# Kernel tuning notes

Hardware: AMD Instinct MI355X
Metric: run time of the kernel (lower is better)

Reference implementation:

```python
import jax
import jax.numpy as jnp
from jax import lax

D_MODEL = 1024
BATCH = 8
SEQ = 4096
DEPTH = 4

CTX_LEN = 256
GRID_W = 64
N_MIXERS = 2
N_NA_LAYERS = (DEPTH + N_MIXERS - 1) // N_MIXERS
N_LRU_LAYERS = DEPTH // N_MIXERS
N_HEADS = 16
HEAD_DIM = D_MODEL // N_HEADS
WIN_ROWS = 8
WIN_COLS = 16
Q_BLOCK_W = 16
K_BLOCK_W = Q_BLOCK_W + WIN_COLS
D_RNN = D_MODEL
LRU_BLOCKS = 16
LRU_BLOCK_W = D_RNN // LRU_BLOCKS
LRU_CONV_W = 4
LRU_C = 8.0
D_FF = 3 * D_MODEL
FFN_CONV_W = 3
N_MODS = 6
EPS = 1e-6


def rms_norm(t, gain):
    tf = t.astype(jnp.float32)
    y = tf * lax.rsqrt(jnp.mean(tf * tf, axis=-1, keepdims=True) + EPS)
    return (y * gain.astype(jnp.float32)).astype(t.dtype)


def modulate(t, gain, shift, scale):
    return rms_norm(t, gain) * (1.0 + scale[:, None, :]) + shift[:, None, :]


def depthwise_conv_centred(t, w, b):
    width, length = w.shape[0], t.shape[1]
    left = width // 2
    tp = jnp.pad(t, ((0, 0), (left, width - 1 - left), (0, 0)))
    y = b + tp[:, 0:length] * w[0]
    for k in range(1, width):
        y = y + tp[:, k:k + length] * w[k]
    return y


def neighbourhood_attention(q, k, v, kc, vc, rpb):
    B, S, H, Dh = q.shape
    rows = S // GRID_W
    wr = min(WIN_ROWS, rows)
    n_cb = GRID_W // Q_BLOCK_W
    scale = Dh ** -0.5
    qg = q.reshape(B, rows, GRID_W, H, Dh)
    kg = k.reshape(B, rows, GRID_W, H, Dh)
    vg = v.reshape(B, rows, GRID_W, H, Dh)
    n_lat = wr * K_BLOCK_W

    def attend_block(idx):
        r = idx // n_cb
        q0 = (idx % n_cb) * Q_BLOCK_W
        rs = jnp.clip(r - WIN_ROWS // 2, 0, rows - wr)
        ks = jnp.clip(q0 - WIN_COLS // 2, 0, GRID_W - K_BLOCK_W)
        qb = lax.dynamic_slice(qg, (0, r, q0, 0, 0), (B, 1, Q_BLOCK_W, H, Dh))[:, 0]
        kb = lax.dynamic_slice(kg, (0, rs, ks, 0, 0), (B, wr, K_BLOCK_W, H, Dh)).reshape(B, n_lat, H, Dh)
        vb = lax.dynamic_slice(vg, (0, rs, ks, 0, 0), (B, wr, K_BLOCK_W, H, Dh)).reshape(B, n_lat, H, Dh)
        q_col = q0 + jnp.arange(Q_BLOCK_W)
        win_start = jnp.clip(q_col - WIN_COLS // 2, 0, GRID_W - WIN_COLS)
        k_col = ks + jnp.arange(K_BLOCK_W)
        col_ok = (k_col[None, :] >= win_start[:, None]) & (k_col[None, :] < win_start[:, None] + WIN_COLS)
        mask = jnp.broadcast_to(col_ok[:, None, :], (Q_BLOCK_W, wr, K_BLOCK_W)).reshape(Q_BLOCK_W, n_lat)
        d_row = rs + jnp.arange(wr) - r + (WIN_ROWS - 1)
        d_col = jnp.clip(k_col[None, :] - q_col[:, None] + (WIN_COLS - 1), 0, 2 * WIN_COLS - 2)
        bias = rpb[:, d_row[None, :, None], d_col[:, None, :]].reshape(H, Q_BLOCK_W, n_lat)
        s_lat = jnp.einsum('bqhd,bkhd->bhqk', qb, kb).astype(jnp.float32) * scale + bias.astype(jnp.float32)[None]
        s_lat = jnp.where(mask[None, None], s_lat, -jnp.inf)
        s_ctx = jnp.einsum('bqhd,bkhd->bhqk', qb, kc).astype(jnp.float32) * scale
        p = jax.nn.softmax(jnp.concatenate([s_lat, s_ctx], axis=-1), axis=-1).astype(v.dtype)
        return (jnp.einsum('bhqk,bkhd->bqhd', p[..., :n_lat], vb)
                + jnp.einsum('bhqk,bkhd->bqhd', p[..., n_lat:], vc))

    out = lax.map(attend_block, jnp.arange(rows * n_cb))
    out = out.reshape(rows, n_cb, B, Q_BLOCK_W, H, Dh).transpose(2, 0, 1, 3, 4, 5)
    return out.reshape(B, S, H * Dh)


def context_attention(qc, kc, vc):
    s = jnp.einsum('bqhd,bkhd->bhqk', qc, kc).astype(jnp.float32) * (qc.shape[-1] ** -0.5)
    p = jax.nn.softmax(s, axis=-1).astype(vc.dtype)
    o = jnp.einsum('bhqk,bkhd->bqhd', p, vc)
    return o.reshape(qc.shape[0], qc.shape[1], -1)


def na_mixer(h, hc, w_qkv, q_gain, k_gain, rpb, w_out, with_ctx):
    B, S, D = h.shape
    qkv = (h @ w_qkv).reshape(B, S, 3, N_HEADS, HEAD_DIM)
    q = rms_norm(qkv[:, :, 0], q_gain)
    k = rms_norm(qkv[:, :, 1], k_gain)
    v = qkv[:, :, 2]
    C = hc.shape[1]
    if with_ctx:
        qkv_c = (hc @ w_qkv).reshape(B, C, 3, N_HEADS, HEAD_DIM)
        qc = rms_norm(qkv_c[:, :, 0], q_gain)
        kc = rms_norm(qkv_c[:, :, 1], k_gain)
        vc = qkv_c[:, :, 2]
    else:
        kv_c = (hc @ w_qkv[:, D:]).reshape(B, C, 2, N_HEADS, HEAD_DIM)
        kc = rms_norm(kv_c[:, :, 0], k_gain)
        vc = kv_c[:, :, 1]
    y = neighbourhood_attention(q, k, v, kc, vc, rpb) @ w_out
    yc = context_attention(qc, kc, vc) @ w_out if with_ctx else None
    return y, yc


def block_diag_linear(t, w, b):
    tb = t.reshape(t.shape[:-1] + (LRU_BLOCKS, LRU_BLOCK_W))
    return jnp.einsum('blnd,nde->blne', tb, w).reshape(t.shape) + b


def _lru_combine(left, right):
    a_l, b_l = left
    a_r, b_r = right
    return a_l * a_r, a_r * b_l + b_r


def rglru(xr, wa, ba, wx, bx, lam, h0, reverse):
    xf = xr.astype(jnp.float32)
    r = jax.nn.sigmoid(block_diag_linear(xf, wa.astype(jnp.float32), ba.astype(jnp.float32)))
    i = jax.nn.sigmoid(block_diag_linear(xf, wx.astype(jnp.float32), bx.astype(jnp.float32)))
    log_a = -LRU_C * r * jax.nn.softplus(-lam.astype(jnp.float32))
    a = jnp.exp(log_a)
    b = jnp.sqrt(-jnp.expm1(2.0 * log_a)) * (i * xf)
    if h0 is not None:
        first = -1 if reverse else 0
        b = b.at[:, first].add(a[:, first] * h0.astype(jnp.float32))
    _, hs = lax.associative_scan(_lru_combine, (a, b), axis=1, reverse=reverse)
    return hs.astype(xr.dtype)


def lru_mixer(h, hc, w_in, conv_w, conv_b, ga_w, ga_b, gx_w, gx_b, lam, w_out, with_ctx):
    gate, rec = jnp.split(h @ w_in, 2, axis=-1)
    xr = depthwise_conv_centred(rec, conv_w, conv_b)
    if with_ctx:
        gate_c, rec_c = jnp.split(hc @ w_in, 2, axis=-1)
    else:
        rec_c = hc @ w_in[:, D_RNN:]
    xr_c = depthwise_conv_centred(rec_c, conv_w, conv_b)
    hs_c_f = rglru(xr_c, ga_w[0], ga_b[0], gx_w[0], gx_b[0], lam[0], None, False)
    hs_f = rglru(xr, ga_w[0], ga_b[0], gx_w[0], gx_b[0], lam[0], hs_c_f[:, -1], False)
    hs_c_b = rglru(xr_c, ga_w[1], ga_b[1], gx_w[1], gx_b[1], lam[1], None, True)
    hs_b = rglru(xr, ga_w[1], ga_b[1], gx_w[1], gx_b[1], lam[1], hs_c_b[:, 0], True)
    y = ((hs_f + hs_b) * jax.nn.gelu(gate, approximate=True)) @ w_out
    yc = ((hs_c_f + hs_c_b) * jax.nn.gelu(gate_c, approximate=True)) @ w_out if with_ctx else None
    return y, yc


def conv_ffn(t, w_up, conv_w, conv_b, w_down):
    u = depthwise_conv_centred(t @ w_up, conv_w, conv_b)
    val, gate = jnp.split(u, 2, axis=-1)
    return (val * jax.nn.silu(gate)) @ w_down


def setup_inputs(seed: int = 0) -> dict:
    key = jax.random.key(seed)
    ks = jax.random.split(key, 32)
    f32 = jnp.float32

    def nrm(k, shape, scale):
        return jax.random.normal(k, shape, f32) * scale

    L, NA, NL = DEPTH, N_NA_LAYERS, N_LRU_LAYERS
    u = jax.random.uniform(ks[20], (NL, 2, D_RNN), f32, 0.9, 0.999)
    a_base = u ** (1.0 / LRU_C)
    lam = jnp.log(a_base) - jnp.log1p(-a_base)
    return {
        'x': nrm(ks[0], (BATCH, SEQ, D_MODEL), 1.0),
        'c': nrm(ks[1], (BATCH, D_MODEL), 1.0),
        'ctx': nrm(ks[2], (BATCH, CTX_LEN, D_MODEL), 1.0),
        'c_ctx': nrm(ks[3], (D_MODEL,), 1.0),
        'ada_w': nrm(ks[4], (L, D_MODEL, N_MODS * D_MODEL), 0.5 * D_MODEL ** -0.5),
        'ada_b': nrm(ks[5], (L, N_MODS * D_MODEL), 0.02),
        'norm_mix': 1.0 + nrm(ks[6], (L, D_MODEL), 0.02),
        'norm_ffn': 1.0 + nrm(ks[7], (L, D_MODEL), 0.02),
        'na_w_qkv': nrm(ks[8], (NA, D_MODEL, 3 * D_MODEL), D_MODEL ** -0.5),
        'na_q_gain': 1.0 + nrm(ks[9], (NA, HEAD_DIM), 0.02),
        'na_k_gain': 1.0 + nrm(ks[10], (NA, HEAD_DIM), 0.02),
        'na_rpb': nrm(ks[11], (NA, N_HEADS, 2 * WIN_ROWS - 1, 2 * WIN_COLS - 1), 0.5),
        'na_w_out': nrm(ks[12], (NA, D_MODEL, D_MODEL), D_MODEL ** -0.5),
        'lru_w_in': nrm(ks[13], (NL, D_MODEL, 2 * D_RNN), D_MODEL ** -0.5),
        'lru_conv_w': nrm(ks[14], (NL, LRU_CONV_W, D_RNN), LRU_CONV_W ** -0.5),
        'lru_conv_b': nrm(ks[15], (NL, D_RNN), 0.02),
        'lru_ga_w': nrm(ks[16], (NL, 2, LRU_BLOCKS, LRU_BLOCK_W, LRU_BLOCK_W), LRU_BLOCK_W ** -0.5),
        'lru_ga_b': nrm(ks[17], (NL, 2, D_RNN), 0.02),
        'lru_gx_w': nrm(ks[18], (NL, 2, LRU_BLOCKS, LRU_BLOCK_W, LRU_BLOCK_W), LRU_BLOCK_W ** -0.5),
        'lru_gx_b': nrm(ks[19], (NL, 2, D_RNN), 0.02),
        'lru_lambda': lam,
        'lru_w_out': nrm(ks[21], (NL, D_RNN, D_MODEL), D_RNN ** -0.5),
        'ffn_w_up': nrm(ks[22], (L, D_MODEL, 2 * D_FF), D_MODEL ** -0.5),
        'ffn_conv_w': nrm(ks[23], (L, FFN_CONV_W, 2 * D_FF), FFN_CONV_W ** -0.5),
        'ffn_conv_b': nrm(ks[24], (L, 2 * D_FF), 0.02),
        'ffn_w_down': nrm(ks[25], (L, D_FF, D_MODEL), D_FF ** -0.5),
    }


def reference(x, c, ctx, c_ctx, ada_w, ada_b, norm_mix, norm_ffn,
              na_w_qkv, na_q_gain, na_k_gain, na_rpb, na_w_out,
              lru_w_in, lru_conv_w, lru_conv_b, lru_ga_w, lru_ga_b,
              lru_gx_w, lru_gx_b, lru_lambda, lru_w_out,
              ffn_w_up, ffn_conv_w, ffn_conv_b, ffn_w_down):
    s_lat = jax.nn.silu(c)
    s_ctx = jax.nn.silu(c_ctx)[None]
    for i in range(DEPTH):
        last = i == DEPTH - 1
        j = i // N_MIXERS
        sh1, sc1, g1, sh2, sc2, g2 = jnp.split(s_lat @ ada_w[i] + ada_b[i], N_MODS, axis=-1)
        csh1, csc1, cg1, csh2, csc2, cg2 = jnp.split(s_ctx @ ada_w[i] + ada_b[i], N_MODS, axis=-1)
        h = modulate(x, norm_mix[i], sh1, sc1)
        hc = modulate(ctx, norm_mix[i], csh1, csc1)
        if i % N_MIXERS == 0:
            y, yc = na_mixer(h, hc, na_w_qkv[j], na_q_gain[j], na_k_gain[j], na_rpb[j],
                             na_w_out[j], not last)
        else:
            y, yc = lru_mixer(h, hc, lru_w_in[j], lru_conv_w[j], lru_conv_b[j],
                              lru_ga_w[j], lru_ga_b[j], lru_gx_w[j], lru_gx_b[j],
                              lru_lambda[j], lru_w_out[j], not last)
        x = x + g1[:, None] * y
        h = modulate(x, norm_ffn[i], sh2, sc2)
        x = x + g2[:, None] * conv_ffn(h, ffn_w_up[i], ffn_conv_w[i], ffn_conv_b[i], ffn_w_down[i])
        if not last:
            ctx = ctx + cg1[:, None] * yc
            hc = modulate(ctx, norm_ffn[i], csh2, csc2)
            ctx = ctx + cg2[:, None] * conv_ffn(hc, ffn_w_up[i], ffn_conv_w[i], ffn_conv_b[i], ffn_w_down[i])
    return x
```

## Files before the change

### kernel.hip

```cpp
#include <hip/hip_runtime.h>
#include <hip/hip_cooperative_groups.h>
#include <cstdio>
#include <cstdint>
namespace cg = cooperative_groups;
__device__ __forceinline__ int opaque_tid() { int t; asm volatile("v_mov_b32 %0, %1" : "=v"(t) : "v"((int)threadIdx.x)); return t; }
__device__ __forceinline__ int opaque_bid() { int t; asm volatile("s_mov_b32 %0, %1" : "=s"(t) : "s"((int)blockIdx.x)); return t; }
#define LAS __attribute__((address_space(3)))
namespace pg8 {
#define PG8_LAS __attribute__((address_space(3)))
typedef unsigned short bf16_t;
typedef short bf16x8 __attribute__((ext_vector_type(8)));
typedef float f32x4 __attribute__((ext_vector_type(4)));
typedef unsigned u32x4 __attribute__((ext_vector_type(4)));
constexpr int BM = 256, BK = 64, HALF = 128, HTB = HALF * BK * 2  , STAGE_BYTES = 8 * HTB, NXCD = 8, WGM = 8;

__host__ __device__ __forceinline__ int lds_byte(int r, int c) { const int st = (r >> 4) * 2 + (c >> 5), rr = r & 15, cc = c & 31, ob = rr * 64 + cc * 2; return st * 1024 + (ob ^ (((ob >> 9) & 1) << 5)); }
__host__ __device__ __forceinline__ void stage_rc(int b, int& R, int& C) { const int st = b / 1024, sb = b % 1024, swz = sb ^ (((sb >> 9) & 1) << 5); R = (st >> 1) * 16 + swz / 64; C = (st & 1) * 32 + (swz % 64) / 2; }
__host__ __device__ __forceinline__ int perm32(int rho) { const int n = rho >> 4, i = rho & 15; return 8 * (i >> 2) + 4 * n + (i & 3); }

struct Unit { int pm, pn, kc; };
struct Gemm { const bf16_t* A; const bf16_t* Bt; int M, N, K; int a_step_rows; int ldk; };

struct StaticOrder {
    int nM, nN, nwg, G, c;
// ... 165 lines not shown
            __builtin_amdgcn_fence(__ATOMIC_ACQUIRE, "agent");
            xb_add(&bar[XB_XGEN(b.x)], 1u);
            asm volatile("s_waitcnt vmcnt(0)" ::: "memory");
        } else {
            XB_SPIN(xb_ld(&bar[XB_XGEN(b.x)]) == gen, bar);
            __builtin_amdgcn_fence(__ATOMIC_ACQUIRE, "agent");
            asm volatile("s_waitcnt vmcnt(0)" ::: "memory");
        }
    }
    __syncthreads();
}


using pg8::bf16_t; using pg8::bf16x8; using pg8::f32x4; using pg8::u32x4;
typedef float f32x16 __attribute__((ext_vector_type(16)));
typedef unsigned u32x2 __attribute__((ext_vector_type(2)));

constexpr int DM = 1024, NB = 8, SEQ = 4096, CTXL = 256, ML = NB * SEQ, MC = NB * CTXL, MT = ML + MC, NH = 16, HD = 64, DFF = 3072;
constexpr int NCHUNK = 34;
constexpr float EPSN = 1e-6f;
constexpr size_t MiB = (size_t)1 << 20, MEL = (size_t)1 << 20;
constexpr size_t WS_MODS = 0, WS_SUM = 1 * MiB, WS_BAR = 8 * MiB, WS_BDW = 9 * MiB, WS_CTXR = 10 * MiB, WS_WB = 18 * MiB, WS_HN = 118 * MiB, WS_R = 186 * MiB, WS_PART = (186 + 272) * MiB, WS_END = 510 * MiB;
constexpr size_t R_Q = 0, R_K = (size_t)MT * DM, R_VT = 2 * (size_t)MT * DM;
constexpr size_t R_GATE = 0, R_REC = (size_t)MT * DM, R_XR = 2 * (size_t)MT * DM, R_YP = 3 * (size_t)MT * DM;
constexpr size_t R_U = 0, R_G = 0;
constexpr int LDS_BYTES = 147456;

enum { OP_PRO = 0, OP_NORM, OP_GQK, OP_GST, OP_GRES, OP_ATTN, OP_LCONV, OP_LRUA, OP_LRUC, OP_FCONV, OP_GUP };
#ifndef DUP_MASK
#define DUP_MASK 0
#endif
#define DUPE(op, i, arg) DUPE_(((DUP_MASK >> op) & 1), op, i, arg)
#define DUPE_(c, op, i, arg) DUPE__(c, op, i, arg)
#define DUPE__(c, op, i, arg) DUPE_##c(op, i, arg)
#define DUPE_0(op, i, arg)
#define DUPE_1(op, i, arg) {op, i, arg, 0},
#if DUP_MASK & 2
#define DN(i, a) {OP_NORM, i, a, 0},
#else
#define DN(i, a)
#endif
#if DUP_MASK & 4
#define DQK(i) {OP_GQK, i, 0, 0},
#else
#define DQK(i)
#endif
#if DUP_MASK & 8
#define DST(i, a) {OP_GST, i, a, 0},
#else
#define DST(i, a)
#endif
#if DUP_MASK & 32
#define DAT(i) {OP_ATTN, i, 1, 0},
#else
#define DAT(i)
#endif
#if DUP_MASK & 64
#define DLC(i) {OP_LCONV, i, 0, 0},
#else
#define DLC(i)
#endif
#if DUP_MASK & 128
#define DLA(i) {OP_LRUA, i, 0, 0},
#else
#define DLA(i)
#endif
#if DUP_MASK & 256
#define DLCC(i) {OP_LRUC, i, 0, 0},
#else
#define DLCC(i)
#endif
#if DUP_MASK & 1024
#define DUP_(i) {OP_GUP, i, 0, 0},
#else
#define DUP_(i)
#endif
#if DUP_MASK & 1
#define DPRO {OP_PRO, 0, 0, 0},
#else
#define DPRO
#endif
#define FFN_OPS(i) DN(i, 1) {OP_NORM, i, 1, 1}, DUP_(i) {OP_GUP, i, 0, 1}, {OP_GRES, i, 2, 1}
#define NA_OPS(i) DN(i, 0) {OP_NORM, i, 0, 1}, DQK(i) {OP_GQK, i, 0, 0}, DST(i, 0) {OP_GST, i, 0, 1}, DAT(i) {OP_ATTN, i, 0, 1}, {OP_GRES, i, 0, 1}, FFN_OPS(i)
#define LRU_OPS(i) DN(i, 0) {OP_NORM, i, 0, 1}, DST(i, 1) {OP_GST, i, 1, 1}, DLC(i) {OP_LCONV, i, 0, 1}, DLA(i) {OP_LRUA, i, 0, 1}, DLCC(i) {OP_LRUC, i, 0, 1}, {OP_GRES, i, 0, 1}, FFN_OPS(i)
#define PROG_INIT { DPRO {OP_PRO, 0, 0, 1}, NA_OPS(0), LRU_OPS(1), NA_OPS(2), LRU_OPS(3) }
__device__ const int PROG[][4] = PROG_INIT;
static const int HOSTPROG[][4] = PROG_INIT;
constexpr int NPROG = (int)(sizeof(HOSTPROG) / sizeof(HOSTPROG[0]));

struct Args { const float* in[26]; float* out; unsigned char* ws; int pc_lo, pc_hi; };

__device__ __forceinline__ unsigned f2bf(float f) { unsigned u = __float_as_uint(f); return (u + 0x7fffu + ((u >> 16) & 1u)) >> 16; }
__device__ __forceinline__ unsigned pk2(float lo, float hi) { return f2bf(lo) | (f2bf(hi) << 16); }
__device__ __forceinline__ float bflo(unsigned w) { return __uint_as_float(w << 16); }
__device__ __forceinline__ float bfhi(unsigned w) { return __uint_as_float(w & 0xffff0000u); }
__device__ __forceinline__ float wave_sum(float v) {
#pragma unroll
    for (int o = 1; o < 64; o <<= 1) v += __shfl_xor(v, o);
    return v;
}
__device__ __forceinline__ float fexp(float x) { return __builtin_amdgcn_exp2f(x * 1.4426950408889634f); }
__device__ __forceinline__ float sigmoidf_(float x) { return __builtin_amdgcn_rcpf(1.0f + __builtin_amdgcn_exp2f(x * -1.4426950408889634f)); }
__device__ __forceinline__ f32x16 mfma32(bf16x8 a, bf16x8 b, f32x16 c) { return __builtin_amdgcn_mfma_f32_32x32x16_bf16(a, b, c, 0, 0, 0); }
__device__ __forceinline__ f32x4 mfma16(bf16x8 a, bf16x8 b, f32x4 c) { return __builtin_amdgcn_mfma_f32_16x16x32_bf16(a, b, c, 0, 0, 0); }

struct EpiStore {
    static constexpr bool PERM = true, AFTER_DRAIN = false;
    bf16_t* O; int ldc; int split_cols; size_t split_stride;
    __device__ __forceinline__ void operator()(const f32x4 (&acc)[2][2][4][2], const pg8::Unit& u, int wr, int wc, int fr, int fq) const {
        const int row0 = u.pm * 256 + wr * 64 + fr; int colt = u.pn * 256; bf16_t* base = O;
        if (split_cols) { const int t = colt / split_cols; base += (size_t)t * split_stride; colt -= t * split_cols; }
        const int col0 = colt + wc * 32 + 8 * fq;
#pragma unroll
        for (int ai = 0; ai < 2; ++ai)
#pragma unroll
            for (int m = 0; m < 4; ++m) { bf16_t* rowp = base + (size_t)(row0 + ai * 128 + m * 16) * ldc + col0;
#pragma unroll
                for (int bj = 0; bj < 2; ++bj) { const f32x4 v0 = acc[ai][bj][m][0], v1 = acc[ai][bj][m][1];
                    u32x4 w; w.x = pg8::cvt_pk_bf16(v0[0], v0[1]); w.y = pg8::cvt_pk_bf16(v0[2], v0[3]); w.z = pg8::cvt_pk_bf16(v1[0], v1[1]); w.w = pg8::cvt_pk_bf16(v1[2], v1[3]);
                    *(u32x4*)(rowp + bj * 128) = w; } }
    }
};
struct EpiQK {
    static constexpr bool PERM = true, AFTER_DRAIN = false;
    bf16_t* Q; bf16_t* K; const float* qg; const float* kg;
    __device__ __forceinline__ void operator()(const f32x4 (&acc)[2][2][4][2], const pg8::Unit& u, int wr, int wc, int fr, int fq) const {
        const int row0 = u.pm * 256 + wr * 64 + fr; const bool isk = u.pn >= 4;
        bf16_t* base = (isk ? K : Q) + (u.pn & 3) * 256 + 64 * wc + 8 * fq;
        const float* g = isk ? kg : qg; const float sc = isk ? 1.0f : 0.125f;
        f32x4 gv[2][2];
#pragma unroll
        for (int bj = 0; bj < 2; ++bj)
#pragma unroll
            for (int n = 0; n < 2; ++n) gv[bj][n] = *(const f32x4*)(g + 32 * bj + 8 * fq + 4 * n) * sc;
#pragma unroll
        for (int ai = 0; ai < 2; ++ai)
#pragma unroll
            for (int m = 0; m < 4; ++m) {
                float ss = 0.f;
#pragma unroll
                for (int bj = 0; bj < 2; ++bj)
#pragma unroll
                    for (int n = 0; n < 2; ++n) { const f32x4 x = acc[ai][bj][m][n]; ss += (x[0] * x[0] + x[1] * x[1]) + (x[2] * x[2] + x[3] * x[3]); }
                ss += __shfl_xor(ss, 16); ss += __shfl_xor(ss, 32);
                const float rs = __builtin_amdgcn_rsqf(ss * (1.0f / 64.0f) + EPSN);
                bf16_t* rowp = base + (size_t)(row0 + ai * 128 + m * 16) * DM;
#pragma unroll
                for (int bj = 0; bj < 2; ++bj) { const f32x4 v0 = acc[ai][bj][m][0] * rs * gv[bj][0], v1 = acc[ai][bj][m][1] * rs * gv[bj][1];
                    u32x4 w; w.x = pg8::cvt_pk_bf16(v0[0], v0[1]); w.y = pg8::cvt_pk_bf16(v0[2], v0[3]); w.z = pg8::cvt_pk_bf16(v1[0], v1[1]); w.w = pg8::cvt_pk_bf16(v1[2], v1[3]);
                    *(u32x4*)(rowp + 32 * bj) = w; }
            }
    }
};
struct EpiRes {
    static constexpr bool PERM = false, AFTER_DRAIN = false;
    const float* in_lat; const float* in_ctx; float* out_lat; float* out_ctx; const float* gate; int row_off;
    __device__ __forceinline__ void operator()(const f32x4 (&acc)[2][2][4][2], const pg8::Unit& u, int wr, int wc, int fr, int fq) const {
        const int R0 = row_off + u.pm * 256;
        const float* inp; float* outp; int bidx;
        if (R0 < ML) { bidx = R0 >> 12; inp = in_lat + (size_t)R0 * DM; outp = out_lat + (size_t)R0 * DM; }
        else { bidx = 8; inp = in_ctx + (size_t)(R0 - ML) * DM; outp = out_ctx + (size_t)(R0 - ML) * DM; }
        const int col0 = u.pn * 256 + wc * 32 + 4 * fq;
        const float* gp = gate + (size_t)bidx * 6144 + col0;
        f32x4 gv[2][2];
#pragma unroll
        for (int bj = 0; bj < 2; ++bj)
#pragma unroll
// ... 457 lines not shown
    for (int jj = 0; jj < 8; ++jj) { I0[jj] = (8 * hh + jj == e) ? (short)0x3F80 : (short)0; I1[jj] = (16 + 8 * hh + jj == e) ? (short)0x3F80 : (short)0; }
    const bool first = (hh == DIR);
    const int chcol = n * 64 + half * 32;
    const float spm = -8.0f * 1.4426950408889634f * sp;
#pragma unroll
    for (int tt = 0; tt < 4; ++tt) {
        const int tile = DIR == 0 ? tt : 3 - tt; const int trow = row0 + tile * 32;
        const bf16_t* ap = XR + (size_t)(trow + tau) * DM + n * 64 + 8 * hh;
        bf16x8 A[4];
#pragma unroll
        for (int kk = 0; kk < 4; ++kk) A[kk] = *(const bf16x8*)(ap + 16 * kk);
        f32x16 ar, ai, xv;
#pragma unroll
        for (int r = 0; r < 16; ++r) { ar[r] = 0.f; ai[r] = 0.f; xv[r] = 0.f; }
#pragma unroll
        for (int kk = 0; kk < 4; ++kk) { ar = mfma32(A[kk], Br[kk], ar); ai = mfma32(A[kk], Bi[kk], ai); }
        const bf16x8 Ax0 = half ? A[2] : A[0], Ax1 = half ? A[3] : A[1];
        xv = mfma32(Ax0, I0, xv); xv = mfma32(Ax1, I1, xv);
        f32x16 av, bv;
#pragma unroll
        for (int r = 0; r < 16; ++r) {
            const float rg = sigmoidf_(ar[r] + bias_r), ig = sigmoidf_(ai[r] + bias_i);
            const float aa = __builtin_amdgcn_exp2f(rg * spm);
            av[r] = aa; bv[r] = __builtin_amdgcn_sqrtf(fmaxf(1.0f - aa * aa, 0.f)) * ig * xv[r];
        }
        float Hl = 0.f, Pl = 1.f;
#pragma unroll
        for (int rr = 0; rr < 16; ++rr) { const int r = DIR == 0 ? rr : 15 - rr; Hl = av[r] * Hl + bv[r]; Pl *= av[r]; }
        const float val = Hl + Pl * hcar, got = __shfl_xor(val, 32);
        const float start = first ? hcar : got;
        float endv;
        f32x16 hs;
        if (APPLY) {
            float hcur = start;
#pragma unroll
            for (int rr = 0; rr < 16; ++rr) { const int r = DIR == 0 ? rr : 15 - rr; hcur = av[r] * hcur + bv[r]; hs[r] = hcur; }
            endv = hcur;
        } else { endv = Hl + Pl * start; }
        const float got2 = __shfl_xor(endv, 32);
        hcar = first ? got2 : endv;
        if (!APPLY) ptot *= Pl * __shfl_xor(Pl, 32);
        if (APPLY) {
            if (DIR == 0) {
#pragma unroll
                for (int r2 = 0; r2 < 8; ++r2) hsf[tile][r2] = pk2(hs[2 * r2], hs[2 * r2 + 1]);
            }
            else {
                const bf16_t* gp = GATE + (size_t)(trow + tau) * DM + chcol + 8 * hh;
                const bf16x8 G0 = *(const bf16x8*)gp, G1 = *(const bf16x8*)(gp + 16);
                f32x16 gv;
#pragma unroll
                for (int r = 0; r < 16; ++r) gv[r] = 0.f;
                gv = mfma32(G0, I0, gv); gv = mfma32(G1, I1, gv);
                bf16_t* yp = YP + (size_t)(trow + 16 * hh) * DM + chcol + e;
#pragma unroll
                for (int r = 0; r < 16; ++r) { const float x = gv[r], u2 = 1.5957691216f * (x + 0.044715f * x * x * x);
                    const float hf = (r & 1) ? bfhi(hsf[tile][r >> 1]) : bflo(hsf[tile][r >> 1]);
                    const float y = (hf + hs[r]) * x * sigmoidf_(u2);
                    yp[(size_t)r * DM] = (bf16_t)f2bf(y); }
            }
        }
    }
}
template <bool APPLY>
__device__ __forceinline__ void lru_phase(const bf16_t* XR, const bf16_t* GATE, bf16_t* YP, const bf16_t* bdw_j, const float* ga_b, const float* gx_b, const float* lam, float* SUM,
                                          int lane, int gw, int NGW) {
    for (int task = gw; task < NB * NCHUNK * 32; task += NGW) {
        const int n2 = task & 31, c = (task >> 5) % NCHUNK, b = task / (32 * NCHUNK);
        const int row0 = c < 2 ? ML + b * CTXL + c * 128 : b * SEQ + (c - 2) * 128;
        const int n = n2 >> 1, half = n2 & 1, ch = n2 * 32 + (lane & 31);
        unsigned hsf[4][8];
#pragma unroll
        for (int dir = 0; dir < 2; ++dir) {
            const float bias_r = ga_b[dir * DM + ch], bias_i = gx_b[dir * DM + ch];
            const float sp = log1pf(__expf(-lam[dir * DM + ch]));
            const int p = dir == 0 ? c : (c < 2 ? 1 - c : 35 - c);
            float* sump = SUM + ((size_t)(dir * NB + b) * NCHUNK) * DM * 2 + (size_t)ch * 2;
            float hcar = 0.f, ptot = 1.f;
            if (APPLY) { for (int pp = 0; pp < p; ++pp) { const float2 ph = *(const float2*)(sump + (size_t)pp * DM * 2); hcar = ph.x * hcar + ph.y; } }
            if (dir == 0) lru_sweep<0, APPLY>(XR, GATE, YP, bdw_j, bias_r, bias_i, sp, row0, n, half, lane, hcar, ptot, hsf);
            else lru_sweep<1, APPLY>(XR, GATE, YP, bdw_j + 2 * 16 * 4096, bias_r, bias_i, sp, row0, n, half, lane, hcar, ptot, hsf);
            if (!APPLY) { if (lane < 32) *(float2*)(sump + (size_t)p * DM * 2) = make_float2(ptot, hcar); }
        }
    }
}

__device__ __forceinline__ void fconv_phase(const bf16_t* U, bf16_t* Gb, const float* cw, const float* cbias, int rbeg, int nrows, int tid, int G) {
    const int total = nrows * 384;
#pragma unroll 1
    for (int it = opaque_bid() * 512 + tid; it < total; it += G * 512) { asm volatile("" : "+v"(it));
        const int r = it / 384, ch = (it % 384) * 8, row = rbeg + r;
        int pos, len; if (row < ML) { pos = row & (SEQ - 1); len = SEQ; } else { pos = (row - ML) & (CTXL - 1); len = CTXL; }
        float va[8], ga[8];
        { const f32x4 b0 = *(const f32x4*)(cbias + ch), b1 = *(const f32x4*)(cbias + ch + 4), c0 = *(const f32x4*)(cbias + DFF + ch), c1 = *(const f32x4*)(cbias + DFF + ch + 4);
#pragma unroll
          for (int e = 0; e < 4; ++e) { va[e] = b0[e]; va[4 + e] = b1[e]; ga[e] = c0[e]; ga[4 + e] = c1[e]; } }
#pragma unroll
        for (int k = 0; k < 3; ++k) { const int t = pos + k - 1;
            if (t >= 0 && t < len) {
                const bf16_t* up = U + (size_t)(r + k - 1) * 6144 + ch;
                const u32x4 v = *(const u32x4*)up, gq = *(const u32x4*)(up + DFF);
                const float* wp = cw + (size_t)k * 6144 + ch;
                const f32x4 w0 = *(const f32x4*)wp, w1 = *(const f32x4*)(wp + 4), x0 = *(const f32x4*)(wp + DFF), x1 = *(const f32x4*)(wp + DFF + 4);
                va[0] += w0[0] * bflo(v.x); va[1] += w0[1] * bfhi(v.x); va[2] += w0[2] * bflo(v.y); va[3] += w0[3] * bfhi(v.y);
                va[4] += w1[0] * bflo(v.z); va[5] += w1[1] * bfhi(v.z); va[6] += w1[2] * bflo(v.w); va[7] += w1[3] * bfhi(v.w);
                ga[0] += x0[0] * bflo(gq.x); ga[1] += x0[1] * bfhi(gq.x); ga[2] += x0[2] * bflo(gq.y); ga[3] += x0[3] * bfhi(gq.y);
                ga[4] += x1[0] * bflo(gq.z); ga[5] += x1[1] * bfhi(gq.z); ga[6] += x1[2] * bflo(gq.w); ga[7] += x1[3] * bfhi(gq.w);
            } }
        float o[8];
#pragma unroll
        for (int e = 0; e < 8; ++e) o[e] = va[e] * ga[e] * sigmoidf_(ga[e]);
        u32x4 w; w.x = pk2(o[0], o[1]); w.y = pk2(o[2], o[3]); w.z = pk2(o[4], o[5]); w.w = pk2(o[6], o[7]);
        *(u32x4*)(Gb + (size_t)r * DFF + ch) = w;
    }
}

template <int OP>
__device__ __forceinline__ void run_op(const Args& a, LAS unsigned char* lds, const int li, const int arg, const int rep) {
    const int tid = opaque_tid(), lane = tid & 63, wave = __builtin_amdgcn_readfirstlane(tid >> 6), G = gridDim.x;
    const int gw = opaque_bid() * 8 + wave, NGW = G * 8;
    unsigned char* ws = a.ws;
    float* MODS = (float*)(ws + WS_MODS);
    float* SUM = (float*)(ws + WS_SUM);
    bf16_t* BDW = (bf16_t*)(ws + WS_BDW);
    float* CTXR = (float*)(ws + WS_CTXR);
    bf16_t* WB = (bf16_t*)(ws + WS_WB);
    bf16_t* HN = (bf16_t*)(ws + WS_HN);
    bf16_t* RR = (bf16_t*)(ws + WS_R);
    const int j = li >> 1;
    const float* mods_l = MODS + (size_t)li * 9 * 6144;
    if constexpr (OP == OP_PRO) {
        prologue(a, lds, tid, lane, wave, G);
    } else if constexpr (OP == OP_NORM) {
        const bool first = (li == 0 && arg == 0);
        const float* gain = (arg ? a.in[7] : a.in[6]) + (size_t)li * DM;
        const int nrows = (arg == 1 && li == 3) ? ML : MT;
        const int npart = first ? 0 : (arg == 1 ? (li == 3 ? 0 : 4) : 6);
        const float* pgate = arg == 1 ? mods_l + 8 * 6144 + 2 * DM : MODS + (size_t)(li - 1) * 9 * 6144 + 8 * 6144 + 5 * DM;
        norm_phase(first ? a.in[0] : a.out, CTXR, HN, gain, mods_l, arg * 3, nrows, lane, gw, NGW, CTXR, (const float*)(ws + WS_PART), npart, pgate);
    } else if constexpr (OP == OP_GQK) {
        pg8::Gemm g{HN, WB + (size_t)j * 4 * MEL, MT, 2048, DM, 0, 0};
        pg8::StaticOrder S; S.init(g.M, g.N, G, opaque_bid());
        EpiQK E{RR + R_Q, RR + R_K, a.in[9] + j * HD, a.in[10] + j * HD};
        pg8::gemm_phase<EpiQK, pg8::StaticOrder>(lds, g, S, E);
    } else if constexpr (OP == OP_GST) {
        pg8::Gemm g; EpiStore E; int c = opaque_bid();
        if (arg == 0) { g = pg8::Gemm{WB + (size_t)j * 4 * MEL + 2 * MEL, HN, DM, MT, DM, 0, 0}; E = EpiStore{RR + R_VT, MT, 0, 0}; c = (c + G - (64 % G)) % G; }
        else if (arg == 1) { g = pg8::Gemm{HN, WB + 8 * MEL + (size_t)j * 3 * MEL, MT, 2048, DM, 0, 0}; E = EpiStore{RR + R_GATE, DM, DM, (size_t)MT * DM}; }
        else { const int rbeg = arg == 2 ? 0 : 16384, nrows = arg == 2 ? 16384 : (li == 3 ? 16384 : 18432);
            g = pg8::Gemm{HN + (size_t)rbeg * DM, WB + 14 * MEL + (size_t)li * 9 * MEL, nrows, 6144, DM, 0, 0}; E = EpiStore{RR + R_U, 6144, 0, 0}; }
        pg8::StaticOrder S; S.init(g.M, g.N, G, c);
        pg8::gemm_phase<EpiStore, pg8::StaticOrder>(lds, g, S, E);
    } else if constexpr (OP == OP_GRES) {
        pg8::Gemm g; EpiRes E;
        const bool l0 = (li == 0 && arg == 0);
        E.in_lat = l0 ? a.in[0] : a.out; E.in_ctx = CTXR; E.out_lat = a.out; E.out_ctx = CTXR; E.row_off = 0;
        const bf16_t* Ap; const bf16_t* Bp; int Kd, gidx;
        if (arg == 0) { gidx = 2; Kd = DM;
            if (li & 1) { Ap = RR + R_YP; Bp = WB + 8 * MEL + (size_t)j * 3 * MEL + 2 * MEL; } else { Ap = RR + R_Q; Bp = WB + (size_t)j * 4 * MEL + 3 * MEL; }
        } else { gidx = 5; Kd = DFF; Ap = RR + R_G; Bp = WB + 14 * MEL + (size_t)li * 9 * MEL + 6 * MEL; }
        E.gate = mods_l + gidx * DM;
        g = pg8::Gemm{Ap, Bp, ML, DM, Kd, 0, 0};
        pg8::StaticOrder S; S.init(g.M, g.N, G, opaque_bid());
        pg8::gemm_phase<EpiRes, pg8::StaticOrder>(lds, g, S, E);
        if (li != 3) {
            const int nkc = Kd == DFF ? 6 : 4;
            pg8::Gemm g2{Ap, Bp, MT, DM, Kd / nkc, 0, Kd};
            CtxSplitOrder S2{nkc, G, opaque_bid(), ML / 256};
            EpiPart E2{(float*)(ws + WS_PART)};
            pg8::gemm_phase<EpiPart, CtxSplitOrder>(lds, g2, S2, E2);
        }
    } else if constexpr (OP == OP_GUP) {
        pg8::Gemm g{HN - DM, WB + 14 * MEL + (size_t)li * 9 * MEL, 138 * 256, 6144, DM, 254, 0};
        pg8::StaticOrder S; S.init(g.M, g.N, G, opaque_bid());
        EpiUpConv E{RR + R_G, a.in[23] + (size_t)li * 3 * 6144, a.in[24] + (size_t)li * 6144, (LAS float*)(lds + 132096)};
        pg8::gemm_phase<EpiUpConv, pg8::StaticOrder>(lds, g, S, E);
    } else if constexpr (OP == OP_ATTN) {
        attn_phase(RR + R_Q, rep ? RR + R_YP : RR + R_Q, RR + R_K, RR + R_VT, a.in[11] + (size_t)j * NH * 465, lds, tid, lane, wave, G);
    } else if constexpr (OP == OP_LCONV) {
        lconv_phase(RR + R_REC, RR + R_XR, a.in[14] + (size_t)j * 4 * DM, a.in[15] + (size_t)j * DM, tid, G);
    } else if constexpr (OP == OP_LRUA) {
        lru_phase<false>(RR + R_XR, RR + R_GATE, RR + R_YP, BDW + (size_t)j * 4 * 16 * 4096, a.in[17] + (size_t)j * 2 * DM, a.in[19] + (size_t)j * 2 * DM, a.in[20] + (size_t)j * 2 * DM, SUM, lane, gw, NGW);
    } else if constexpr (OP == OP_LRUC) {
        lru_phase<true>(RR + R_XR, RR + R_GATE, RR + R_YP, BDW + (size_t)j * 4 * 16 * 4096, a.in[17] + (size_t)j * 2 * DM, a.in[19] + (size_t)j * 2 * DM, a.in[20] + (size_t)j * 2 * DM, SUM, lane, gw, NGW);
    } else if constexpr (OP == OP_FCONV) {
        const int rbeg = arg == 2 ? 0 : 16384, nrows = arg == 2 ? 16384 : (li == 3 ? 16384 : 18432);
        fconv_phase(RR + R_U, RR + R_G, a.in[23] + (size_t)li * 3 * 6144, a.in[24] + (size_t)li * 6144, rbeg, nrows, tid, G);
    }
}

#ifdef MULTI_LAUNCH
template <int OP> __global__ void __launch_bounds__(512, 2) op_kernel(Args a, int li, int arg) {
    extern __shared__ __attribute__((aligned(16))) unsigned char lds_raw[];
    run_op<OP>(a, (LAS unsigned char*)lds_raw, li, arg, 0);
}
template <int OP> static void launch_op(const Args& a, int li, int arg, int grid, hipStream_t stream) {
    static bool attr = false;
    if (!attr) { (void)hipFuncSetAttribute((const void*)op_kernel<OP>, hipFuncAttributeMaxDynamicSharedMemorySize, LDS_BYTES); attr = true; }
    hipLaunchKernelGGL(op_kernel<OP>, dim3(grid), dim3(512), LDS_BYTES, stream, a, li, arg);
}
#else
__global__ void __launch_bounds__(512, 2) fwd_kernel(Args a) {
    extern __shared__ __attribute__((aligned(16))) unsigned char lds_raw[];
    LAS unsigned char* lds = (LAS unsigned char*)lds_raw;
    cg::grid_group grid = cg::this_grid();
    volatile LAS unsigned* bst = (volatile LAS unsigned*)(lds + 131072 + 64);
    if (threadIdx.x < 4) bst[threadIdx.x] = 0u;
    __syncthreads();
    const XcdBarrier bar = xcd_barrier_post((unsigned*)(a.ws + WS_BAR), bst);
    typedef const __attribute__((address_space(4))) Args* KArgP;
    const int pc_lo = a.pc_lo, pc_hi = a.pc_hi;
    for (int pc = pc_lo; pc < pc_hi; ++pc) {
        const int op = PROG[pc][0], li = PROG[pc][1], arg = PROG[pc][2], sync = PROG[pc][3];
        KArgP kap = (KArgP)__builtin_amdgcn_kernarg_segment_ptr();
        asm volatile("" : "+s"(kap));
        const Args& a = *(const Args*)kap;
        const int rep = (op == OP_ATTN) ? arg : 0;
        switch (op) {
            case OP_PRO: run_op<OP_PRO>(a, lds, li, arg, rep); break;
            case OP_NORM: run_op<OP_NORM>(a, lds, li, arg, rep); break;
            case OP_GQK: run_op<OP_GQK>(a, lds, li, arg, rep); break;
            case OP_GST: run_op<OP_GST>(a, lds, li, arg, rep); break;
            case OP_GRES: run_op<OP_GRES>(a, lds, li, arg, rep); break;
            case OP_ATTN: run_op<OP_ATTN>(a, lds, li, arg, rep); break;
            case OP_LCONV: run_op<OP_LCONV>(a, lds, li, arg, rep); break;
            case OP_LRUA: run_op<OP_LRUA>(a, lds, li, arg, rep); break;
            case OP_LRUC: run_op<OP_LRUC>(a, lds, li, arg, rep); break;
            default: run_op<OP_GUP>(a, lds, li, arg, rep); break;
        }
        if (sync && pc + 1 < pc_hi) { if (pc == 0) grid.sync(); else xcd_barrier(bar); }
    }
}
#endif

extern "C" void kernel_launch(void* const* d_in, const int* in_sizes, int n_in, void* d_out, int out_size, void* d_ws, size_t ws_size, hipStream_t stream) {
    static int grid = 0;
    if (grid == 0) {
        if (n_in != 26 || out_size != ML * DM || ws_size < WS_END) { fprintf(stderr, "kernel_launch: unexpected shapes: n_in %d out %d ws %zu (need %zu)\n", n_in, out_size, ws_size, (size_t)WS_END); grid = -1; return; }
        int dev = 0, cus = 0, per_cu = 1;
        (void)hipGetDevice(&dev);
        (void)hipDeviceGetAttribute(&cus, hipDeviceAttributeMultiprocessorCount, dev);
#ifndef MULTI_LAUNCH
        if (hipFuncSetAttribute((const void*)fwd_kernel, hipFuncAttributeMaxDynamicSharedMemorySize, LDS_BYTES) != hipSuccess) { fprintf(stderr, "kernel_launch: hipFuncSetAttribute failed\n"); grid = -1; return; }
        if (hipOccupancyMaxActiveBlocksPerMultiprocessor(&per_cu, (const void*)fwd_kernel, 512, LDS_BYTES) != hipSuccess || per_cu < 1) { fprintf(stderr, "kernel_launch: occupancy query gave %d\n", per_cu); per_cu = 1; }
        (void)hipGetLastError();
#endif
        grid = cus * per_cu;
        fprintf(stderr, "kernel_launch: grid %d (cus %d x %d), ws %zu\n", grid, cus, per_cu, ws_size);
    }
    if (grid < 0) return;
    Args a{};
    for (int i = 0; i < 26; ++i) a.in[i] = (const float*)d_in[i];
    a.out = (float*)d_out; a.ws = (unsigned char*)d_ws;
    a.pc_lo = 0; a.pc_hi = NPROG;
#ifdef MULTI_LAUNCH
    for (int pc = 0; pc < NPROG; ++pc) {
        const int op = HOSTPROG[pc][0], li = HOSTPROG[pc][1], arg = HOSTPROG[pc][2];
        switch (op) {
            case OP_PRO: launch_op<OP_PRO>(a, li, arg, grid, stream); break;
            case OP_NORM: launch_op<OP_NORM>(a, li, arg, grid, stream); break;
            case OP_GQK: launch_op<OP_GQK>(a, li, arg, grid, stream); break;
            case OP_GST: launch_op<OP_GST>(a, li, arg, grid, stream); break;
            case OP_GRES: launch_op<OP_GRES>(a, li, arg, grid, stream); break;
            case OP_ATTN: launch_op<OP_ATTN>(a, li, arg, grid, stream); break;
            case OP_LCONV: launch_op<OP_LCONV>(a, li, arg, grid, stream); break;
            case OP_LRUA: launch_op<OP_LRUA>(a, li, arg, grid, stream); break;
            case OP_LRUC: launch_op<OP_LRUC>(a, li, arg, grid, stream); break;
// ... 11 lines not shown
```

Before: 6.344 ms.

## Replace two-pass chunked LRU scan with single-pass per-block scan

Removes the separate LRU scan phase that wrote per-chunk carry summaries to global memory and a second pass that reapplied them, along with the grid-wide barrier between them. Each workgroup now owns one (batch, channel-group) item and scans it sequentially in segments, combining carries across waves through LDS. The forward direction stores its states in bf16 to a scratch buffer, and the backward pass reads them back to form the gated output. The cost is less parallelism: the grid is limited to NB*32 items with a sequential segment loop, plus extra scratch traffic for the stored states. It also reuses the HN buffer as scratch, which must be free at this point.

```diff
diff --git a/kernel.hip b/kernel.hip
--- a/kernel.hip
+++ b/kernel.hip
@@ -271,7 +271,7 @@
 #endif
 #define FFN_OPS(i) DN(i, 1) {OP_NORM, i, 1, 1}, DUP_(i) {OP_GUP, i, 0, 1}, {OP_GRES, i, 2, 1}
 #define NA_OPS(i) DN(i, 0) {OP_NORM, i, 0, 1}, DQK(i) {OP_GQK, i, 0, 0}, DST(i, 0) {OP_GST, i, 0, 1}, DAT(i) {OP_ATTN, i, 0, 1}, {OP_GRES, i, 0, 1}, FFN_OPS(i)
-#define LRU_OPS(i) DN(i, 0) {OP_NORM, i, 0, 1}, DST(i, 1) {OP_GST, i, 1, 1}, DLC(i) {OP_LCONV, i, 0, 1}, DLA(i) {OP_LRUA, i, 0, 1}, DLCC(i) {OP_LRUC, i, 0, 1}, {OP_GRES, i, 0, 1}, FFN_OPS(i)
+#define LRU_OPS(i) DN(i, 0) {OP_NORM, i, 0, 1}, DST(i, 1) {OP_GST, i, 1, 1}, DLC(i) {OP_LCONV, i, 0, 1}, DLCC(i) {OP_LRUC, i, 0, 1}, {OP_GRES, i, 0, 1}, FFN_OPS(i)
 #define PROG_INIT { DPRO {OP_PRO, 0, 0, 1}, NA_OPS(0), LRU_OPS(1), NA_OPS(2), LRU_OPS(3) }
 __device__ const int PROG[][4] = PROG_INIT;
 static const int HOSTPROG[][4] = PROG_INIT;
@@ -895,6 +895,122 @@
             else lru_sweep<1, APPLY>(XR, GATE, YP, bdw_j + 2 * 16 * 4096, bias_r, bias_i, sp, row0, n, half, lane, hcar, ptot, hsf);
             if (!APPLY) { if (lane < 32) *(float2*)(sump + (size_t)p * DM * 2) = make_float2(ptot, hcar); }
         }
+    }
+}
+
+template <int DIR>
+__device__ __forceinline__ void lru_dir(const bf16_t* XR, const bf16_t* GATE, bf16_t* YP, u32x4* HSF, const bf16_t* bdw_dir, float bias_r, float bias_i, float sp,
+                                        int b, int n2, int lane, int wave, LAS float* xl) {
+    const int e = lane & 31, hh = lane >> 5, n = n2 >> 1, half = n2 & 1;
+    const int tau = 16 * ((e >> 2) & 1) + (e & 3) + 4 * (e >> 3);
+    bf16x8 Br[4], Bi[4];
+    const bf16_t* wrp = bdw_dir + (size_t)n * 4096 + (half * 32 + e) * 64 + 8 * hh;
+    const bf16_t* wip = wrp + 16 * 4096;
+#pragma unroll
+    for (int kk = 0; kk < 4; ++kk) { Br[kk] = *(const bf16x8*)(wrp + 16 * kk); Bi[kk] = *(const bf16x8*)(wip + 16 * kk); }
+    bf16x8 I0, I1;
+#pragma unroll
+    for (int jj = 0; jj < 8; ++jj) { I0[jj] = (8 * hh + jj == e) ? (short)0x3F80 : (short)0; I1[jj] = (16 + 8 * hh + jj == e) ? (short)0x3F80 : (short)0; }
+    const bool first = (hh == DIR);
+    const int chcol = n * 64 + half * 32;
+    const float spm = -8.0f * 1.4426950408889634f * sp;
+    float segcar = 0.f;
+#pragma unroll 1
+    for (int seg = 0; seg < 9; ++seg) {
+        f32x16 av[2], bv[2]; float Hl[2], Pl[2]; int trow[2]; bool valid[2];
+        float hloc = 0.f, ploc = 1.f;
+#pragma unroll
+        for (int k = 0; k < 2; ++k) {
+            const int q = seg * 16 + wave * 2 + k; valid[k] = q < 136;
+            const int T = DIR == 0 ? q : (q < 8 ? 7 - q : 143 - q);
+            trow[k] = T < 8 ? ML + b * CTXL + 32 * T : b * SEQ + 32 * (T - 8);
+            if (valid[k]) {
+                const bf16_t* ap = XR + (size_t)(trow[k] + tau) * DM + n * 64 + 8 * hh;
+                bf16x8 A[4];
+#pragma unroll
+                for (int kk = 0; kk < 4; ++kk) A[kk] = *(const bf16x8*)(ap + 16 * kk);
+                f32x16 ar, ai, xv;
+#pragma unroll
+                for (int r = 0; r < 16; ++r) { ar[r] = 0.f; ai[r] = 0.f; xv[r] = 0.f; }
+#pragma unroll
+                for (int kk = 0; kk < 4; ++kk) { ar = mfma32(A[kk], Br[kk], ar); ai = mfma32(A[kk], Bi[kk], ai); }
+                const bf16x8 Ax0 = half ? A[2] : A[0], Ax1 = half ? A[3] : A[1];
+                xv = mfma32(Ax0, I0, xv); xv = mfma32(Ax1, I1, xv);
+#pragma unroll
+                for (int r = 0; r < 16; ++r) {
+                    const float rg = sigmoidf_(ar[r] + bias_r), ig = sigmoidf_(ai[r] + bias_i);
+                    const float aa = __builtin_amdgcn_exp2f(rg * spm);
+                    av[k][r] = aa; bv[k][r] = __builtin_amdgcn_sqrtf(fmaxf(1.0f - aa * aa, 0.f)) * ig * xv[r];
+                }
+            } else {
+#pragma unroll
+                for (int r = 0; r < 16; ++r) { av[k][r] = 1.0f; bv[k][r] = 0.0f; }
+            }
+            float H = 0.f, P = 1.f;
+#pragma unroll
+            for (int rr = 0; rr < 16; ++rr) { const int r = DIR == 0 ? rr : 15 - rr; H = av[k][r] * H + bv[k][r]; P *= av[k][r]; }
+            Hl[k] = H; Pl[k] = P;
+            const float val = H + P * hloc, got = __shfl_xor(val, 32);
+            const float st2 = first ? hloc : got;
+            const float endv = H + P * st2, got2 = __shfl_xor(endv, 32);
+            hloc = first ? got2 : endv;
+            ploc *= P * __shfl_xor(P, 32);
+        }
+        LAS float* slot = xl + ((seg & 1) * 8 + wave) * 64 + e * 2;
+        if (lane < 32) { slot[0] = ploc; slot[1] = hloc; }
+        __syncthreads();
+        float c = segcar, hcar = segcar;
+#pragma unroll
+        for (int w = 0; w < 8; ++w) { const LAS float* sp_ = xl + ((seg & 1) * 8 + w) * 64 + e * 2; const float P = sp_[0], H = sp_[1]; if (w == wave) hcar = c; c = P * c + H; }
+        segcar = c;
+#pragma unroll
+        for (int k = 0; k < 2; ++k) {
+            if (valid[k]) {
+                const float val = Hl[k] + Pl[k] * hcar, got = __shfl_xor(val, 32);
+                float hcur = first ? hcar : got;
+                f32x16 hs;
+#pragma unroll
+                for (int rr = 0; rr < 16; ++rr) { const int r = DIR == 0 ? rr : 15 - rr; hcur = av[k][r] * hcur + bv[k][r]; hs[r] = hcur; }
+                const float got2 = __shfl_xor(hcur, 32);
+                hcar = first ? got2 : hcur;
+                const int tg = trow[k] < ML ? (trow[k] >> 12) * 136 + 8 + ((trow[k] & (SEQ - 1)) >> 5) : b * 136 + ((trow[k] - ML - b * CTXL) >> 5);
+                u32x4* hp = HSF + (((size_t)tg * 32 + n2) * 64 + lane) * 2;
+                if (DIR == 0) {
+                    u32x4 w0, w1;
+                    w0.x = pk2(hs[0], hs[1]); w0.y = pk2(hs[2], hs[3]); w0.z = pk2(hs[4], hs[5]); w0.w = pk2(hs[6], hs[7]);
+                    w1.x = pk2(hs[8], hs[9]); w1.y = pk2(hs[10], hs[11]); w1.z = pk2(hs[12], hs[13]); w1.w = pk2(hs[14], hs[15]);
+                    hp[0] = w0; hp[1] = w1;
+                } else {
+                    const u32x4 w0 = hp[0], w1 = hp[1];
+                    const unsigned hw[8] = {w0.x, w0.y, w0.z, w0.w, w1.x, w1.y, w1.z, w1.w};
+                    const bf16_t* gp = GATE + (size_t)(trow[k] + tau) * DM + chcol + 8 * hh;
+                    const bf16x8 G0 = *(const bf16x8*)gp, G1 = *(const bf16x8*)(gp + 16);
+                    f32x16 gv;
+#pragma unroll
+                    for (int r = 0; r < 16; ++r) gv[r] = 0.f;
+                    gv = mfma32(G0, I0, gv); gv = mfma32(G1, I1, gv);
+                    bf16_t* yp = YP + (size_t)(trow[k] + 16 * hh) * DM + chcol + e;
+#pragma unroll
+                    for (int r = 0; r < 16; ++r) { const float x = gv[r], u2 = 1.5957691216f * (x + 0.044715f * x * x * x);
+                        const float hf = (r & 1) ? bfhi(hw[r >> 1]) : bflo(hw[r >> 1]);
+                        const float y = (hf + hs[r]) * x * sigmoidf_(u2);
+                        yp[(size_t)r * DM] = (bf16_t)f2bf(y); }
+                }
+            }
+        }
+    }
+}
+__device__ __forceinline__ void lru_block_phase(const bf16_t* XR, const bf16_t* GATE, bf16_t* YP, u32x4* HSF, const bf16_t* bdw_j, const float* ga_b, const float* gx_b, const float* lam,
+                                                LAS unsigned char* lds, int lane, int wave, int G) {
+    LAS float* xl = (LAS float*)lds;
+    for (int item = opaque_bid(); item < NB * 32; item += G) {
+        const int b = item >> 5, n2 = item & 31, ch = n2 * 32 + (lane & 31);
+        { const float bias_r = ga_b[ch], bias_i = gx_b[ch], sp = log1pf(__expf(-lam[ch]));
+          lru_dir<0>(XR, GATE, YP, HSF, bdw_j, bias_r, bias_i, sp, b, n2, lane, wave, xl); }
+        __syncthreads();
+        { const float bias_r = ga_b[DM + ch], bias_i = gx_b[DM + ch], sp = log1pf(__expf(-lam[DM + ch]));
+          lru_dir<1>(XR, GATE, YP, HSF, bdw_j + 2 * 16 * 4096, bias_r, bias_i, sp, b, n2, lane, wave, xl); }
+        __syncthreads();
     }
 }
 
@@ -993,9 +1109,8 @@
     } else if constexpr (OP == OP_LCONV) {
         lconv_phase(RR + R_REC, RR + R_XR, a.in[14] + (size_t)j * 4 * DM, a.in[15] + (size_t)j * DM, tid, G);
     } else if constexpr (OP == OP_LRUA) {
-        lru_phase<false>(RR + R_XR, RR + R_GATE, RR + R_YP, BDW + (size_t)j * 4 * 16 * 4096, a.in[17] + (size_t)j * 2 * DM, a.in[19] + (size_t)j * 2 * DM, a.in[20] + (size_t)j * 2 * DM, SUM, lane, gw, NGW);
     } else if constexpr (OP == OP_LRUC) {
-        lru_phase<true>(RR + R_XR, RR + R_GATE, RR + R_YP, BDW + (size_t)j * 4 * 16 * 4096, a.in[17] + (size_t)j * 2 * DM, a.in[19] + (size_t)j * 2 * DM, a.in[20] + (size_t)j * 2 * DM, SUM, lane, gw, NGW);
+        lru_block_phase(RR + R_XR, RR + R_GATE, RR + R_YP, (u32x4*)HN, BDW + (size_t)j * 4 * 16 * 4096, a.in[17] + (size_t)j * 2 * DM, a.in[19] + (size_t)j * 2 * DM, a.in[20] + (size_t)j * 2 * DM, lds, lane, wave, G);
     } else if constexpr (OP == OP_FCONV) {
         const int rbeg = arg == 2 ? 0 : 16384, nrows = arg == 2 ? 16384 : (li == 3 ? 16384 : 18432);
         fconv_phase(RR + R_U, RR + R_G, a.in[23] + (size_t)li * 3 * 6144, a.in[24] + (size_t)li * 6144, rbeg, nrows, tid, G);
```

Result: faster. 6.035 ms (-4.9%).
